# Performance work log

Measured on AMD Instinct MI355X. Metric: run time of the kernel, lower is better.

The kernel has to match this reference:

```python
"""Hybrid decoder layer with parallel head groups (Hymba-style) and adaLN conditioning.

Per layer (DEPTH layers, each with its own parameters):
  mod = silu(c) @ W_ada + b_ada -> (shift1, scale1, gate1, shift2, scale2, gate2), each (B, 1, D)
  h   = RMSNorm(x) * (1 + scale1) + shift1
  p   = h @ W_in  (one combined projection, columns split among head groups):
        [q | k | v | forget-logits] for forgetting-attention heads,
        [x_in | B | C] for short gated convolution channel groups
  A: forgetting attention (FoX): QK-RMSNorm per head, logits q.k/sqrt(d) + F[t] - F[s],
     F = cumsum(log sigmoid(w_f.x + b_f)), causal, swept in 128-query blocks over key prefixes
  B: short gated conv (LFM2): B * causal_dwconv3(C * x_in)
  x   = x + gate1 * (concat(A, B) @ W_out)
  h2  = RMSNorm(x) * (1 + scale2) + shift2
  ConvFFN: u = causal_dwconv3(h2 @ W_up); y = (silu(u_gate) * u_val) @ W_down
  x   = x + gate2 * y
Inputs: x (BATCH, SEQ, D_MODEL), c (BATCH, D_MODEL), per-layer weights with leading DEPTH axis.
Output: (BATCH, SEQ, D_MODEL).
"""
import jax, jax.numpy as jnp
from jax import lax
import numpy as np

D_MODEL = 1024
BATCH = 8
SEQ = 2048
DEPTH = 1

D_MIX = D_MODEL
HEAD_DIM = 64
ATTN_WIDTH = D_MIX // 2
ATTN_HEADS = ATTN_WIDTH // HEAD_DIM
CONV_DIM = D_MIX - ATTN_WIDTH
CONV_K = 3
D_FF = 2816
BLOCK_Q = 128
EPS = 1e-6
N_MOD = 6
IN_SPLITS = (ATTN_WIDTH, 2 * ATTN_WIDTH, 3 * ATTN_WIDTH, 3 * ATTN_WIDTH + ATTN_HEADS,
             3 * ATTN_WIDTH + ATTN_HEADS + CONV_DIM, 3 * ATTN_WIDTH + ATTN_HEADS + 2 * CONV_DIM)
D_IN = 3 * ATTN_WIDTH + ATTN_HEADS + 3 * CONV_DIM


def rmsnorm(x, g):
    xf = x.astype(jnp.float32)
    xf = xf * lax.rsqrt(jnp.mean(xf * xf, axis=-1, keepdims=True) + EPS)
    return (xf * g.astype(jnp.float32)).astype(x.dtype)


def causal_dwconv(u, w):
    s = u.shape[1]
    up = jnp.pad(u, ((0, 0), (CONV_K - 1, 0), (0, 0)))
    y = w[0] * up[:, 0:s]
    for k in range(1, CONV_K):
        y = y + w[k] * up[:, k:k + s]
    return y


def forgetting_attention(q, k, v, logf):
    b, s, h, dh = q.shape
    fcum = jnp.cumsum(logf, axis=1)
    fcum = jnp.transpose(fcum, (0, 2, 1))
    scale = 1.0 / np.sqrt(dh)
    outs = []
    for i in range(s // BLOCK_Q):
        q0, q1 = i * BLOCK_Q, (i + 1) * BLOCK_Q
        qb = q[:, q0:q1]
        kb = k[:, :q1]
        vb = v[:, :q1]
        logits = jnp.einsum('bqhd,bkhd->bhqk', qb, kb).astype(jnp.float32) * scale
        logits = logits + fcum[:, :, q0:q1, None] - fcum[:, :, None, :q1]
        q_pos = q0 + jnp.arange(BLOCK_Q)
        k_pos = jnp.arange(q1)
        causal = k_pos[None, :] <= q_pos[:, None]
        logits = jnp.where(causal[None, None], logits, -jnp.inf)
        p = jax.nn.softmax(logits, axis=-1).astype(v.dtype)
        outs.append(jnp.einsum('bhqk,bkhd->bqhd', p, vb))
    return jnp.concatenate(outs, axis=1)


def hybrid_layer(x, c_act, w_ada, b_ada, norm1_g, w_in, b_forget, q_norm_g, k_norm_g,
                 conv_mix_w, w_out, norm2_g, w_up, ffn_conv_w, w_down):
    b, s, _ = x.shape
    mod = (c_act @ w_ada + b_ada)[:, None, :]
    sh1, sc1, g1, sh2, sc2, g2 = jnp.split(mod, N_MOD, axis=-1)

    h = rmsnorm(x, norm1_g) * (1 + sc1) + sh1
    proj = h @ w_in
    q, k, v, fg, xin, bg, cg = jnp.split(proj, IN_SPLITS, axis=-1)
    q = rmsnorm(q.reshape(b, s, ATTN_HEADS, HEAD_DIM), q_norm_g)
    k = rmsnorm(k.reshape(b, s, ATTN_HEADS, HEAD_DIM), k_norm_g)
    v = v.reshape(b, s, ATTN_HEADS, HEAD_DIM)
    logf = jax.nn.log_sigmoid((fg + b_forget).astype(jnp.float32))
    attn = forgetting_attention(q, k, v, logf).reshape(b, s, ATTN_WIDTH)

    conv = bg * causal_dwconv(cg * xin, conv_mix_w)

    mixed = jnp.concatenate([attn, conv], axis=-1)
    x = x + g1 * (mixed @ w_out)

    h2 = rmsnorm(x, norm2_g) * (1 + sc2) + sh2
    u = causal_dwconv(h2 @ w_up, ffn_conv_w)
    u_gate, u_val = jnp.split(u, 2, axis=-1)
    y = (jax.nn.silu(u_gate) * u_val) @ w_down
    return x + g2 * y


def setup_inputs(seed: int = 0) -> dict:
    key = jax.random.key(seed)
    ks = jax.random.split(key, 16)
    f32 = jnp.float32
    nrm = lambda k, shape, std: jax.random.normal(k, shape, f32) * std
    return {
        "x": nrm(ks[0], (BATCH, SEQ, D_MODEL), 1.0),
        "c": nrm(ks[1], (BATCH, D_MODEL), 1.0),
        "w_ada": nrm(ks[2], (DEPTH, D_MODEL, N_MOD * D_MODEL), 0.5 * D_MODEL ** -0.5),
        "b_ada": nrm(ks[3], (DEPTH, N_MOD * D_MODEL), 0.02),
        "norm1_g": 1.0 + nrm(ks[4], (DEPTH, D_MODEL), 0.02),
        "w_in": nrm(ks[5], (DEPTH, D_MODEL, D_IN), D_MODEL ** -0.5),
        "b_forget": jax.random.uniform(ks[6], (DEPTH, ATTN_HEADS), f32, 1.0, 4.0),
        "q_norm_g": 1.0 + nrm(ks[7], (DEPTH, HEAD_DIM), 0.02),
        "k_norm_g": 1.0 + nrm(ks[8], (DEPTH, HEAD_DIM), 0.02),
        "conv_mix_w": nrm(ks[9], (DEPTH, CONV_K, CONV_DIM), CONV_K ** -0.5),
        "w_out": nrm(ks[10], (DEPTH, D_MIX, D_MODEL), D_MIX ** -0.5),
        "norm2_g": 1.0 + nrm(ks[11], (DEPTH, D_MODEL), 0.02),
        "w_up": nrm(ks[12], (DEPTH, D_MODEL, 2 * D_FF), D_MODEL ** -0.5),
        "ffn_conv_w": nrm(ks[13], (DEPTH, CONV_K, 2 * D_FF), CONV_K ** -0.5),
        "w_down": nrm(ks[14], (DEPTH, D_FF, D_MODEL), D_FF ** -0.5),
    }


def reference(x, c, w_ada, b_ada, norm1_g, w_in, b_forget, q_norm_g, k_norm_g,
              conv_mix_w, w_out, norm2_g, w_up, ffn_conv_w, w_down):
    c_act = jax.nn.silu(c)
    for l in range(DEPTH):
        x = hybrid_layer(x, c_act, w_ada[l], b_ada[l], norm1_g[l], w_in[l], b_forget[l],
                         q_norm_g[l], k_norm_g[l], conv_mix_w[l], w_out[l], norm2_g[l],
                         w_up[l], ffn_conv_w[l], w_down[l])
    return x
```

## Files before the change

### kernel.hip

```cpp
#include <hip/hip_runtime.h>
#include <hip/hip_cooperative_groups.h>
#include <cstdio>
#include <cstdint>
namespace cg = cooperative_groups;
namespace pg8 {
#define PG8_LAS __attribute__((address_space(3)))
typedef unsigned short bf16_t;
typedef short bf16x8 __attribute__((ext_vector_type(8)));
typedef float f32x4 __attribute__((ext_vector_type(4)));
typedef unsigned u32x4 __attribute__((ext_vector_type(4)));
constexpr int BM = 256, BK = 64, HALF = 128, HTB = HALF * BK * 2  , STAGE_BYTES = 8 * HTB, NXCD = 8, WGM = 8;

__host__ __device__ __forceinline__ int lds_byte(int r, int c) { const int st = (r >> 4) * 2 + (c >> 5), rr = r & 15, cc = c & 31, ob = rr * 64 + cc * 2; return st * 1024 + (ob ^ (((ob >> 9) & 1) << 5)); }
__host__ __device__ __forceinline__ void stage_rc(int b, int& R, int& C) { const int st = b / 1024, sb = b % 1024, swz = sb ^ (((sb >> 9) & 1) << 5); R = (st >> 1) * 16 + swz / 64; C = (st & 1) * 32 + (swz % 64) / 2; }
__host__ __device__ __forceinline__ int perm32(int rho) { const int n = rho >> 4, i = rho & 15; return 8 * (i >> 2) + 4 * n + (i & 3); }

struct Unit { int pm, pn; };
struct Gemm { const bf16_t* A; const bf16_t* Bt; int M, N, K; };

struct StaticOrder {
    int nM, nN, nwg, G, c;
    __host__ __device__ void init(int M, int N, int G_, int c_) { nM = M / BM; nN = N / BM; nwg = nM * nN; G = G_; c = c_; }
    __host__ __device__ bool next(int i, Unit& u) const {
        const long L = (long)i * G + c; if (L >= nwg) return false;
// ... 120 lines not shown
#undef PG8_SB
#undef PG8_STAGE
#undef PG8_LDA
#undef PG8_LDB
#undef PG8_MMA
#undef PG8_WAIT_V
#undef PG8_WAIT_L
#undef PG8_BAR
#undef PG8_SCHED
}
}
#define LAS __attribute__((address_space(3)))
typedef unsigned short bf16_t;
typedef short bf16x8 __attribute__((ext_vector_type(8)));
typedef float f32x4 __attribute__((ext_vector_type(4)));
typedef float f32x16 __attribute__((ext_vector_type(16)));
typedef unsigned u32x4 __attribute__((ext_vector_type(4)));
typedef unsigned u32x2 __attribute__((ext_vector_type(2)));
constexpr int T_ = 16384, D_ = 1024, S_ = 2048, NH = 8, DFF = 2816, DIN = 3080, NMOD = 6144, HALFC = 1408;
constexpr float EPS = 1e-6f;
constexpr float LOG2E = 1.4426950408889634f;
constexpr float C2 = 0.125f * LOG2E;
constexpr size_t MiB = 1u << 20;
constexpr size_t WS_MOD = 0, WS_BIAS2 = 256 * 1024, WS_ROWSS = 31 * MiB, WS_BAR = 640 * 1024, WS_LOGF = 1 * MiB, WS_QAUG = 2 * MiB, WS_KAUG = 4 * MiB,
    WS_WIN = 6 * MiB, WS_WOUT = 12 * MiB, WS_WUP = 14 * MiB, WS_WDOWN = 25 * MiB, WS_H = 32 * MiB, WS_Q = 64 * MiB, WS_K = 80 * MiB,
    WS_VT = 96 * MiB, WS_Z = 112 * MiB, WS_BG = 128 * MiB, WS_MIX = 144 * MiB, WS_ACT = 160 * MiB, WS_TAIL = 30 * MiB + 512 * 1024;
constexpr int LDS_BYTES = 139328;
constexpr int XCH_OFF = 131072 + 64;

struct Params {
    const float *x, *c, *w_ada, *b_ada, *n1g, *w_in, *b_f, *qg, *kg, *cmw, *w_out, *n2g, *w_up, *fcw, *w_down;
    float* out; unsigned char* ws;
};

__device__ __forceinline__ float wave_sum(float v) {
#pragma unroll
    for (int o = 1; o < 64; o <<= 1) v += __shfl_xor(v, o);
    return v;
}
__device__ __forceinline__ unsigned f2bf(float f) { unsigned u = __builtin_bit_cast(unsigned, f); return (u + 0x7fffu + ((u >> 16) & 1u)) >> 16; }
__device__ __forceinline__ float bf2f(unsigned h) { return __builtin_bit_cast(float, h << 16); }
__device__ __forceinline__ unsigned pk2(float lo, float hi) { return pg8::cvt_pk_bf16(lo, hi); }
typedef float f32x2_t __attribute__((ext_vector_type(2))); typedef __bf16 bf16x2_t __attribute__((ext_vector_type(2)));
__device__ __forceinline__ unsigned cvtpk_s(float lo, float hi) { f32x2_t v = {lo, hi}; bf16x2_t b = __builtin_convertvector(v, bf16x2_t); return __builtin_bit_cast(unsigned, b); }
__device__ __forceinline__ void unpack8(u32x4 w, float (&f)[8]) {
    f[0] = bf2f(w.x & 0xffffu); f[1] = __builtin_bit_cast(float, w.x & 0xffff0000u);
    f[2] = bf2f(w.y & 0xffffu); f[3] = __builtin_bit_cast(float, w.y & 0xffff0000u);
    f[4] = bf2f(w.z & 0xffffu); f[5] = __builtin_bit_cast(float, w.z & 0xffff0000u);
    f[6] = bf2f(w.w & 0xffffu); f[7] = __builtin_bit_cast(float, w.w & 0xffff0000u);
}
__device__ __forceinline__ u32x4 pack8(const float (&f)[8]) { u32x4 w; w.x = pk2(f[0], f[1]); w.y = pk2(f[2], f[3]); w.z = pk2(f[4], f[5]); w.w = pk2(f[6], f[7]); return w; }

__device__ __forceinline__ void transpose_item(const float* W, int N, int K, bf16_t* WT, int dstrow0, int srccol0, int k0, LAS float* scr, int lane) {
#pragma unroll 8
    for (int i = 0; i < 32; ++i) { const int kk = 2 * i + (lane >> 5); scr[kk * 33 + (lane & 31)] = W[(size_t)(k0 + kk) * N + srccol0 + (lane & 31)]; }
    asm volatile("s_waitcnt lgkmcnt(0)" ::: "memory");
    const int c = lane & 7;
#pragma unroll
    for (int j = 0; j < 4; ++j) { const int n = (lane >> 3) + 8 * j; const LAS float* s = scr + (8 * c) * 33 + n;
        u32x4 o; o.x = pk2(s[0 * 33], s[1 * 33]); o.y = pk2(s[2 * 33], s[3 * 33]); o.z = pk2(s[4 * 33], s[5 * 33]); o.w = pk2(s[6 * 33], s[7 * 33]);
        *(u32x4*)(WT + (size_t)(dstrow0 + n) * K + k0 + 8 * c) = o; }
    asm volatile("s_waitcnt lgkmcnt(0)" ::: "memory");
}
__device__ __forceinline__ int win_src(int p0) {
    const int pn = p0 >> 8, c = p0 & 255, bj = c >> 7, wc = (c & 127) >> 5;
    if (pn < 6) return (pn >> 1) * 512 + (4 * (pn & 1) + wc) * 64 + 32 * bj;
    if (pn < 10) return (bj == 0 ? 1544 : 2568) + 128 * (pn - 6) + (c & 127);
    return 2056 + 256 * (pn - 10) + c;
}
__device__ __forceinline__ int wup_src(int p0) { const int j = p0 >> 8, c = p0 & 255; return (c < 128) ? 128 * j + c : DFF + 128 * j + (c - 128); }

__device__ __forceinline__ void gemv_item(const float* W, int N, int n0, const float* bias, const LAS float* vecs, LAS float* red, float* out, int tid) {
    const int cgp = tid & 15, kg = tid >> 4;
    float acc[8][4];
#pragma unroll
    for (int b = 0; b < 8; ++b)
#pragma unroll
        for (int j = 0; j < 4; ++j) acc[b][j] = 0.f;
#pragma unroll 4
    for (int i = 0; i < 32; ++i) { const int k = kg + 32 * i; const f32x4 w = *(const f32x4*)(W + (size_t)k * N + n0 + 4 * cgp);
#pragma unroll
        for (int b = 0; b < 8; ++b) { const float v = vecs[b * 1024 + k]; acc[b][0] += v * w.x; acc[b][1] += v * w.y; acc[b][2] += v * w.z; acc[b][3] += v * w.w; } }
#pragma unroll
    for (int b = 0; b < 8; ++b) *(LAS f32x4*)(red + (kg * 8 + b) * 64 + 4 * cgp) = (f32x4){acc[b][0], acc[b][1], acc[b][2], acc[b][3]};
    __syncthreads();
    { const int b = tid >> 6, col = tid & 63; float s = 0.f;
#pragma unroll 8
      for (int g = 0; g < 32; ++g) s += red[(g * 8 + b) * 64 + col];
      out[(size_t)b * N + n0 + col] = s + (bias ? bias[n0 + col] : 0.f); }
    __syncthreads();
}

__device__ __forceinline__ void phase0(const Params& p, LAS unsigned char* lds, int tid, int lane, int wave) {
    float* mod = (float*)(p.ws + WS_MOD);
    if (blockIdx.x < 96) {
        LAS float* vecs = (LAS float*)lds; LAS float* red = (LAS float*)(lds + 32768);
        for (int i = tid; i < 8192; i += 512) { const float v = p.c[i]; vecs[i] = v / (1.f + __expf(-v)); }
        __syncthreads();
        gemv_item(p.w_ada, NMOD, 64 * blockIdx.x, p.b_ada, vecs, red, mod, tid);
    }
    LAS float* scr = (LAS float*)(lds + wave * 8704);
    constexpr int I_IN = 16 * 96, I_OUT = 16 * 32, I_UP = 16 * 176, I_DN = 44 * 32, NIT = I_IN + I_OUT + I_UP + I_DN;
    const int gw = blockIdx.x * 8 + wave, NGW = gridDim.x * 8;
    for (int it = gw; it < NIT; it += NGW) {
        int r = it;
        if (r < I_IN) { const int kb = r / 96, nb = r % 96; transpose_item(p.w_in, DIN, 1024, (bf16_t*)(p.ws + WS_WIN), 32 * nb, win_src(32 * nb), 64 * kb, scr, lane); continue; } r -= I_IN;
        if (r < I_OUT) { const int kb = r / 32, nb = r % 32; transpose_item(p.w_out, 1024, 1024, (bf16_t*)(p.ws + WS_WOUT), 32 * nb, 32 * nb, 64 * kb, scr, lane); continue; } r -= I_OUT;
        if (r < I_UP) { const int kb = r / 176, nb = r % 176; transpose_item(p.w_up, 2 * DFF, 1024, (bf16_t*)(p.ws + WS_WUP), 32 * nb, wup_src(32 * nb), 64 * kb, scr, lane); continue; } r -= I_UP;
        { const int kb = r / 32, nb = r % 32; transpose_item(p.w_down, 1024, DFF, (bf16_t*)(p.ws + WS_WDOWN), 32 * nb, 32 * nb, 64 * kb, scr, lane); }
    }
}

__device__ __forceinline__ void phase1(const Params& p, LAS unsigned char* lds, int tid, int lane, int wave) {
    const float* mod = (const float*)(p.ws + WS_MOD);
    if (blockIdx.x < 88) {
        LAS float* vecs = (LAS float*)lds; LAS float* red = (LAS float*)(lds + 32768);
        for (int i = tid; i < 8192; i += 512) vecs[i] = mod[(i >> 10) * NMOD + 3072 + (i & 1023)];
        __syncthreads();
        gemv_item(p.w_up, 2 * DFF, 64 * blockIdx.x, nullptr, vecs, red, (float*)(p.ws + WS_BIAS2), tid);
    }
    LAS float* wf = (LAS float*)lds;
    for (int i = tid; i < 8192; i += 512) { const int k = i >> 3, h = i & 7; wf[h * 1024 + k] = p.w_in[(size_t)k * DIN + 1536 + h]; }
    __syncthreads();
    bf16_t* hb = (bf16_t*)(p.ws + WS_H); float* logf = (float*)(p.ws + WS_LOGF);
    const int gw = blockIdx.x * 8 + wave, NGW = gridDim.x * 8;
    for (int row = gw; row < T_; row += NGW) {
        const int b = row >> 11; const float* xr = p.x + (size_t)row * D_; const float* mb = mod + b * NMOD;
        f32x4 v[4]; float ss = 0.f;
#pragma unroll
        for (int j = 0; j < 4; ++j) { v[j] = *(const f32x4*)(xr + 4 * lane + 256 * j); ss += (v[j].x * v[j].x + v[j].y * v[j].y) + (v[j].z * v[j].z + v[j].w * v[j].w); }
        const float rstd = rsqrtf(wave_sum(ss) * (1.f / D_) + EPS);
#pragma unroll
        for (int j = 0; j < 4; ++j) { const int col = 4 * lane + 256 * j;
            const f32x4 g = *(const f32x4*)(p.n1g + col), sc = *(const f32x4*)(mb + 1024 + col), sh = *(const f32x4*)(mb + col);
            v[j] = (v[j] * rstd) * g * (sc + 1.f) + sh;
            u32x2 w; w.x = pk2(v[j].x, v[j].y); w.y = pk2(v[j].z, v[j].w);
            *(u32x2*)(hb + (size_t)row * D_ + col) = w; }
        float fg[8];
#pragma unroll
        for (int h = 0; h < 8; ++h) { float s = 0.f;
#pragma unroll
            for (int j = 0; j < 4; ++j) { const f32x4 w = *(const LAS f32x4*)(wf + h * 1024 + 4 * lane + 256 * j); s += (v[j].x * w.x + v[j].y * w.y) + (v[j].z * w.z + v[j].w * w.w); }
            fg[h] = wave_sum(s); }
        float z = fg[0];
#pragma unroll
        for (int h = 1; h < 8; ++h) z = (lane == h) ? fg[h] : z;
        if (lane < 8) { z += p.b_f[lane]; logf[(size_t)row * 8 + lane] = fminf(z, 0.f) - log1pf(expf(-fabsf(z))); }
    }
    __syncthreads();
}

__device__ __forceinline__ void scan_item(const Params& p, LAS unsigned char* lds, int bh, int tid, int lane, int wave) {
    const float* logf = (const float*)(p.ws + WS_LOGF); const int b = bh >> 3, h = bh & 7;
    LAS float* wt = (LAS float*)lds;
    float a[4];
#pragma unroll
    for (int i = 0; i < 4; ++i) a[i] = logf[((size_t)(b * S_ + 4 * tid + i)) * 8 + h];
    a[1] += a[0]; a[2] += a[1]; a[3] += a[2];
    float sc = a[3];
#pragma unroll
    for (int o = 1; o < 64; o <<= 1) { const float y = __shfl_up(sc, o); if (lane >= o) sc += y; }
    if (lane == 63) wt[wave] = sc;
    __syncthreads();
    float off = sc - a[3];
    for (int w = 0; w < wave; ++w) off += wt[w];
    u32x4* qa = (u32x4*)(p.ws + WS_QAUG) + (size_t)bh * S_ + 4 * tid; u32x4* ka = (u32x4*)(p.ws + WS_KAUG) + (size_t)bh * S_ + 4 * tid;
#pragma unroll
    for (int i = 0; i < 4; ++i) { const float F = (off + a[i]) * LOG2E;
        const unsigned hi = f2bf(F); const float r1 = F - bf2f(hi); const unsigned mid = f2bf(r1); const float r2 = r1 - bf2f(mid); const unsigned lo = f2bf(r2);
        u32x4 q, k; q.x = hi | (mid << 16); q.y = lo | (0x3F80u << 16); q.z = 0x3F803F80u; q.w = 0u;
        k.x = 0x3F803F80u; k.y = 0x3F80u | ((hi ^ 0x8000u) << 16); k.z = (mid ^ 0x8000u) | ((lo ^ 0x8000u) << 16); k.w = 0u;
        qa[i] = q; ka[i] = k; }
    __syncthreads();
}
struct EpiIn {
    static constexpr bool PERM = true, AFTER_DRAIN = false;
    bf16_t *Q, *K, *Vt, *Z, *BG; const float *qg, *kg;
    __device__ __forceinline__ void operator()(const f32x4 (&acc)[2][2][4][2], const pg8::Unit& u, int wr, int wc, int fr, int fq) const {
        const int pn = u.pn; const int row0 = u.pm * 256 + wr * 64 + fr;
        if (pn < 4) {
            const bool isq = pn < 2; const float* g = isq ? qg : kg; bf16_t* dst = isq ? Q : K; const int head = 4 * (pn & 1) + wc; const float mul = isq ? C2 : 1.f;
            f32x4 gv[2][2];
#pragma unroll
// ... 16 lines not shown
                    for (int bj = 0; bj < 2; ++bj) { const f32x4 v0 = acc[ai][bj][m][0] * rinv * gv[bj][0], v1 = acc[ai][bj][m][1] * rinv * gv[bj][1];
                        u32x4 w; w.x = pk2(v0.x, v0.y); w.y = pk2(v0.z, v0.w); w.z = pk2(v1.x, v1.y); w.w = pk2(v1.z, v1.w);
                        *(u32x4*)(dst + row * 512 + head * 64 + 32 * bj + 8 * fq) = w; }
                }
        } else if (pn < 6) {
            const int head = 4 * (pn & 1) + wc, b = u.pm >> 3;
            bf16_t* vb = Vt + (size_t)((b * 8 + head) * 64) * S_;
#pragma unroll
            for (int ai = 0; ai < 2; ++ai)
#pragma unroll
                for (int m = 0; m < 4; ++m) { const int t = (row0 + ai * 128 + m * 16) & (S_ - 1);
                    const int tp = (t & ~15) | (((t >> 2) & 1) << 3) | (((t >> 3) & 1) << 2) | (t & 3);
#pragma unroll
                    for (int bj = 0; bj < 2; ++bj)
#pragma unroll
                        for (int n = 0; n < 2; ++n) { const f32x4 a = acc[ai][bj][m][n]; const int d = 32 * bj + 8 * fq + 4 * n;
                            vb[(unsigned)((d + 0) * S_ + tp)] = (bf16_t)f2bf(a.x); vb[(unsigned)((d + 1) * S_ + tp)] = (bf16_t)f2bf(a.y);
                            vb[(unsigned)((d + 2) * S_ + tp)] = (bf16_t)f2bf(a.z); vb[(unsigned)((d + 3) * S_ + tp)] = (bf16_t)f2bf(a.w); }
                }
        } else if (pn < 10) {
            const int ch0 = 128 * (pn - 6) + 32 * wc + 8 * fq;
#pragma unroll
            for (int ai = 0; ai < 2; ++ai)
#pragma unroll
                for (int m = 0; m < 4; ++m) { const unsigned row = (unsigned)(row0 + ai * 128 + m * 16);
                    const f32x4 v0 = acc[ai][0][m][0] * acc[ai][1][m][0], v1 = acc[ai][0][m][1] * acc[ai][1][m][1];
                    u32x4 w; w.x = pk2(v0.x, v0.y); w.y = pk2(v0.z, v0.w); w.z = pk2(v1.x, v1.y); w.w = pk2(v1.z, v1.w);
                    *(u32x4*)(Z + row * 512 + ch0) = w; }
        } else {
#pragma unroll
            for (int ai = 0; ai < 2; ++ai)
#pragma unroll
                for (int m = 0; m < 4; ++m) { const unsigned row = (unsigned)(row0 + ai * 128 + m * 16);
#pragma unroll
                    for (int bj = 0; bj < 2; ++bj) { const f32x4 v0 = acc[ai][bj][m][0], v1 = acc[ai][bj][m][1];
                        u32x4 w; w.x = pk2(v0.x, v0.y); w.y = pk2(v0.z, v0.w); w.z = pk2(v1.x, v1.y); w.w = pk2(v1.z, v1.w);
                        *(u32x4*)(BG + row * 512 + 256 * (pn - 10) + 128 * bj + 32 * wc + 8 * fq) = w; } }
        }
    }
};
struct EpiOut {
    static constexpr bool PERM = true, AFTER_DRAIN = false;
    const float* x; const float* mod; const float* n2g; float* out; bf16_t* A2; float* rowss; bf16_t* A2tail;
    __device__ __forceinline__ void operator()(const f32x4 (&acc)[2][2][4][2], const pg8::Unit& u, int wr, int wc, int fr, int fq) const {
        const int b = u.pm >> 3, colb = u.pn * 256 + wc * 32 + 8 * fq; const int row0 = u.pm * 256 + wr * 64 + fr;
        const float* mb = mod + b * NMOD;
        f32x4 g1v[2][2], gm[2][2];
#pragma unroll
        for (int bj = 0; bj < 2; ++bj)
#pragma unroll
            for (int n = 0; n < 2; ++n) { const int col = colb + 128 * bj + 4 * n; g1v[bj][n] = *(const f32x4*)(mb + 2048 + col);
                gm[bj][n] = *(const f32x4*)(n2g + col) * (*(const f32x4*)(mb + 4096 + col) + 1.f); }
#pragma unroll
        for (int ai = 0; ai < 2; ++ai)
#pragma unroll
            for (int m = 0; m < 4; ++m) { const unsigned row = (unsigned)(row0 + ai * 128 + m * 16); float ss = 0.f;
#pragma unroll
                for (int bj = 0; bj < 2; ++bj) { f32x4 x1[2];
#pragma unroll
                    for (int n = 0; n < 2; ++n) { const unsigned off = row * D_ + colb + 128 * bj + 4 * n;
                        x1[n] = *(const f32x4*)(x + off) + g1v[bj][n] * acc[ai][bj][m][n]; *(f32x4*)(out + off) = x1[n];
                        ss += (x1[n].x * x1[n].x + x1[n].y * x1[n].y) + (x1[n].z * x1[n].z + x1[n].w * x1[n].w); x1[n] = x1[n] * gm[bj][n]; }
                    u32x4 w; w.x = pk2(x1[0].x, x1[0].y); w.y = pk2(x1[0].z, x1[0].w); w.z = pk2(x1[1].x, x1[1].y); w.w = pk2(x1[1].z, x1[1].w);
                    *(u32x4*)(A2 + row * D_ + colb + 128 * bj) = w;
                    { const unsigned t = row & (S_ - 1); if (t >= 2016u) *(u32x4*)(A2tail + ((row >> 11) * 32 + (t - 2016u)) * D_ + colb + 128 * bj) = w; } }
                ss += __shfl_xor(ss, 16); ss += __shfl_xor(ss, 32);
                if (fq == 0) rowss[row * 16 + u.pn * 4 + wc] = ss; }
    }
};
struct EpiUp {
    static constexpr bool PERM = true, AFTER_DRAIN = false;
    const float* rowss; const float* bias2; bf16_t* U; int half;
    __device__ __forceinline__ void operator()(const f32x4 (&acc)[2][2][4][2], const pg8::Unit& u, int wr, int wc, int fr, int fq) const {
        const int b = u.pm >> 3; const int row0 = u.pm * 256 + wr * 64 + fr;
        f32x4 bv[2][2];
#pragma unroll
        for (int bj = 0; bj < 2; ++bj)
#pragma unroll
            for (int n = 0; n < 2; ++n) bv[bj][n] = *(const f32x4*)(bias2 + b * (2 * DFF) + bj * DFF + half * HALFC + 128 * u.pn + 32 * wc + 8 * fq + 4 * n);
#pragma unroll
        for (int ai = 0; ai < 2; ++ai)
#pragma unroll
            for (int m = 0; m < 4; ++m) { const unsigned row = (unsigned)(row0 + ai * 128 + m * 16); const f32x4 s4 = *(const f32x4*)(rowss + row * 16 + 4 * fq); float sq = (s4.x + s4.y) + (s4.z + s4.w); sq += __shfl_xor(sq, 16); sq += __shfl_xor(sq, 32);
                const float rstd = rsqrtf(sq * (1.f / D_) + EPS);
#pragma unroll
                for (int bj = 0; bj < 2; ++bj) { const f32x4 v0 = acc[ai][bj][m][0] * rstd + bv[bj][0], v1 = acc[ai][bj][m][1] * rstd + bv[bj][1];
                    u32x4 w; w.x = pk2(v0.x, v0.y); w.y = pk2(v0.z, v0.w); w.z = pk2(v1.x, v1.y); w.w = pk2(v1.z, v1.w);
                    *(u32x4*)(U + (row * DFF + 256 * u.pn + 128 * bj + 32 * wc + 8 * fq)) = w; } }
    }
};

__device__ __forceinline__ float dpp_f(float old, float src, int which) {
    const int o = __builtin_bit_cast(int, old), v = __builtin_bit_cast(int, src); int r;
    if (which == 0) r = __builtin_amdgcn_update_dpp(o, v, 0x111, 0xf, 0xf, false);
    else if (which == 1) r = __builtin_amdgcn_update_dpp(o, v, 0x112, 0xf, 0xf, false);
    else if (which == 2) r = __builtin_amdgcn_update_dpp(o, v, 0x121, 0xf, 0xf, false);
    else r = __builtin_amdgcn_update_dpp(o, v, 0x122, 0xf, 0xf, false);
    return __builtin_bit_cast(float, r);
}
struct UpOrder : pg8::StaticOrder {
    long tail_off;
    __device__ __forceinline__ long a_off(int pm, size_t) const { return pm < 64 ? ((long)((pm >> 3) * S_ + 254 * (pm & 7) - 2)) * (D_ * 2) : tail_off; }
};
struct EpiUpF {
    static constexpr bool PERM = true, AFTER_DRAIN = false;
    const float* rowss; const float* bias2; const float* fcw; bf16_t* act; LAS float* xch;
    __device__ __forceinline__ void operator()(f32x4 (&acc)[2][2][4][2], const pg8::Unit& u, int wr, int wc, int fr, int fq) const {
        if (u.pm == 64) run<true>(acc, u, wr, wc, fr, fq); else run<false>(acc, u, wr, wc, fr, fq);
    }
    template <bool tail> __device__ __forceinline__ void run(f32x4 (&acc)[2][2][4][2], const pg8::Unit& u, int wr, int wc, int fr_in, int fq_in) const {
        int fr = fr_in, fq = fq_in; asm volatile("" : "+v"(fr), "+v"(fq));
        fr &= 15; fq &= 3;
        const int pm = u.pm, pn = u.pn; const int breg = pm >> 3, ireg = pm & 7;
        const int rbase = wr * 64 + fr, colg = 32 * wc + 8 * fq, chan0 = 128 * pn + colg;
        const int tok0 = breg * S_ + 254 * ireg - 2;
        const bool zfirst = !tail && ireg == 0 && wr == 0 && fr < 2;
        float rstd[2][4];
#pragma unroll
        for (int ai = 0; ai < 2; ++ai)
#pragma unroll
// ... 2 lines not shown
                const f32x4 s4 = *(const f32x4*)(rowss + (unsigned)grow * 16 + 4 * fq); float sq = (s4.x + s4.y) + (s4.z + s4.w); sq += __shfl_xor(sq, 16); sq += __shfl_xor(sq, 32);
                rstd[ai][m] = rsqrtf(sq * (1.f / D_) + EPS);
            }
#pragma unroll
        for (int ai = 0; ai < 2; ++ai) { const float* bp = bias2 + (tail ? (4 * ai + 2 * wr + 1) : breg) * (2 * DFF) + chan0;
#pragma unroll
            for (int bj = 0; bj < 2; ++bj)
#pragma unroll
                for (int n = 0; n < 2; ++n) { const f32x4 v = acc[ai][bj][3][n] * rstd[ai][3] + *(const f32x4*)(bp + bj * DFF + 4 * n);
                    if (fr >= 14) *(LAS f32x4*)(xch + (((2 * ai + wr) * 2 + (fr - 14)) * 256 + 128 * bj + colg + 4 * n)) = v; } }
        asm volatile("s_waitcnt lgkmcnt(0)" ::: "memory"); __builtin_amdgcn_s_barrier(); asm volatile("" ::: "memory");
#pragma unroll
        for (int n = 0; n < 2; ++n) {
            const float* wp = fcw + chan0 + 4 * n;
            const f32x4 wg0 = *(const f32x4*)(wp), wg1 = *(const f32x4*)(wp + 2 * DFF), wg2 = *(const f32x4*)(wp + 4 * DFF);
            const f32x4 wv0 = *(const f32x4*)(wp + DFF), wv1 = *(const f32x4*)(wp + 3 * DFF), wv2 = *(const f32x4*)(wp + 5 * DFF);
            f32x4 bg = (f32x4){0.f, 0.f, 0.f, 0.f}, bvl = bg;
            if (!tail) { bg = *(const f32x4*)(bias2 + breg * (2 * DFF) + chan0 + 4 * n); bvl = *(const f32x4*)(bias2 + breg * (2 * DFF) + DFF + chan0 + 4 * n); }
#pragma unroll
            for (int ai = 0; ai < 2; ++ai) {
                const int slot = 2 * ai + wr - 1;
                f32x4 g14 = (f32x4){0.f, 0.f, 0.f, 0.f}, g15 = g14, v14 = g14, v15 = g14;
                if (slot >= 0) { const LAS float* xp = xch + (slot * 2) * 256 + colg + 4 * n;
                    g14 = *(const LAS f32x4*)(xp); g15 = *(const LAS f32x4*)(xp + 256); v14 = *(const LAS f32x4*)(xp + 128); v15 = *(const LAS f32x4*)(xp + 256 + 128); }
                f32x4 pg = g14, pv = g14;
#pragma unroll
                for (int m = 0; m < 4; ++m) {
                    const int r = rbase + 128 * ai + 16 * m;
                    if (tail) { const float* bp = bias2 + (4 * ai + 2 * wr + (m >> 1)) * (2 * DFF) + chan0 + 4 * n; bg = *(const f32x4*)(bp); bvl = *(const f32x4*)(bp + DFF); }
                    f32x4 cg_ = acc[ai][0][m][n] * rstd[ai][m] + bg, cv_ = acc[ai][1][m][n] * rstd[ai][m] + bvl;
                    if (ai == 0 && m == 0) { if (zfirst) { cg_ = (f32x4){0.f, 0.f, 0.f, 0.f}; cv_ = cg_; } }
                    float o[4];
#pragma unroll
                    for (int e = 0; e < 4; ++e) {
                        float o1g, o2g, o1v, o2v;
                        if (m == 0) { o1g = g15[e]; o2g = (fr == 0) ? g14[e] : g15[e]; o1v = v15[e]; o2v = (fr == 0) ? v14[e] : v15[e]; }
                        else { o1g = dpp_f(0.f, pg[e], 2); o2g = dpp_f(0.f, pg[e], 3); o1v = dpp_f(0.f, pv[e], 2); o2v = dpp_f(0.f, pv[e], 3); }
                        const float p1g = dpp_f(o1g, cg_[e], 0), p2g = dpp_f(o2g, cg_[e], 1), p1v = dpp_f(o1v, cv_[e], 0), p2v = dpp_f(o2v, cv_[e], 1);
                        const float G = wg0[e] * p2g + wg1[e] * p1g + wg2[e] * cg_[e], V = wv0[e] * p2v + wv1[e] * p1v + wv2[e] * cv_[e];
                        o[e] = G * __builtin_amdgcn_rcpf(1.f + __expf(-G)) * V;
                    }
                    pg = cg_; pv = cv_;
                    bool outv; int tg;
                    if (tail) { outv = (m & 1) != 0; tg = (r >> 5) * S_ + 2016 + (r & 31); } else { outv = r >= 2; tg = tok0 + r; }
                    if (outv) { u32x2 w; w.x = pk2(o[0], o[1]); w.y = pk2(o[2], o[3]); *(u32x2*)(act + ((unsigned)tg * DFF + chan0 + 4 * n)) = w; }
                    __builtin_amdgcn_sched_barrier(0);
                }
            }
        }
    }
};
struct EpiDown {
    static constexpr bool PERM = true, AFTER_DRAIN = false;
    const float* mod; float* out;
    __device__ __forceinline__ void operator()(const f32x4 (&acc)[2][2][4][2], const pg8::Unit& u, int wr, int wc, int fr, int fq) const {
        const int b = u.pm >> 3, colb = u.pn * 256 + wc * 32 + 8 * fq; const int row0 = u.pm * 256 + wr * 64 + fr;
        const float* mb = mod + b * NMOD + 5120;
        f32x4 g2v[2][2];
#pragma unroll
        for (int bj = 0; bj < 2; ++bj)
#pragma unroll
            for (int n = 0; n < 2; ++n) g2v[bj][n] = *(const f32x4*)(mb + colb + 128 * bj + 4 * n);
#pragma unroll
        for (int ai = 0; ai < 2; ++ai)
#pragma unroll
            for (int m = 0; m < 4; ++m) { const unsigned row = (unsigned)(row0 + ai * 128 + m * 16);
#pragma unroll
                for (int bj = 0; bj < 2; ++bj)
#pragma unroll
                    for (int n = 0; n < 2; ++n) { float* q = out + row * D_ + colb + 128 * bj + 4 * n; *(f32x4*)q = *(const f32x4*)q + g2v[bj][n] * acc[ai][bj][m][n]; } }
    }
};

__device__ __forceinline__ int crow(int r, int hi) { return (r & 3) + 8 * (r >> 2) + 4 * hi; }
constexpr int AB_K = 0, AB_V = 9216, AB_A = 18432, ABUF = 19456, A_LW = 2 * ABUF;
__device__ __forceinline__ void attn_unit(const Params& p, LAS unsigned char* lds, int bh, int qb, float mshift, int tid, int lane, int wave) {
    const int r32 = lane & 31, hi = lane >> 5, b = bh >> 3, h = bh & 7;
    const bf16_t* Qg = (const bf16_t*)(p.ws + WS_Q); const bf16_t* Kg = (const bf16_t*)(p.ws + WS_K); const bf16_t* Vg = (const bf16_t*)(p.ws + WS_VT);
    const u32x4* qaug = (const u32x4*)(p.ws + WS_QAUG) + (size_t)bh * S_; const u32x4* kaug = (const u32x4*)(p.ws + WS_KAUG) + (size_t)bh * S_;
    bf16_t* mix = (bf16_t*)(p.ws + WS_MIX);
    const int q_rel = 32 * wave + r32, tq = 256 * qb + q_rel;
    bf16x8 qr[4], qa;
    { const bf16_t* qp = Qg + ((size_t)(b * S_ + tq)) * 512 + h * 64 + 8 * hi;
#pragma unroll
      for (int d0 = 0; d0 < 4; ++d0) qr[d0] = *(const bf16x8*)(qp + 16 * d0);
      u32x4 t = qaug[tq]; if (hi) t = (u32x4){0u, 0u, 0u, 0u}; qa = __builtin_bit_cast(bf16x8, t); }
    f32x16 o[2]; float lsum = 0.f;
#pragma unroll
    for (int i = 0; i < 16; ++i) { o[0][i] = 0.f; o[1][i] = 0.f; }
    const int NT = 4 * (qb + 1);
    const int srow = tid >> 3, sch = tid & 7;
    const bf16_t* kp = Kg + ((size_t)(b * S_ + srow)) * 512 + h * 64 + 8 * sch;
    const bf16_t* vp = Vg + ((size_t)(bh * 64 + srow)) * S_ + 8 * sch;
    u32x4 kreg = *(const u32x4*)kp, vreg = *(const u32x4*)vp, areg = (u32x4){0u, 0u, 0u, 0u};
    if (tid < 64) areg = kaug[tid];
    { LAS unsigned char* bb = lds; *(LAS u32x4*)(bb + AB_K + srow * 144 + sch * 16) = kreg; *(LAS u32x4*)(bb + AB_V + srow * 144 + sch * 16) = vreg; if (tid < 64) *(LAS u32x4*)(bb + AB_A + tid * 16) = areg; }
    __syncthreads();
    for (int j = 0; j < NT; ++j) {
        const bool more = (j + 1 < NT);
        if (more) { kreg = *(const u32x4*)(kp + (size_t)(j + 1) * 64 * 512); vreg = *(const u32x4*)(vp + (j + 1) * 64); if (tid < 64) areg = kaug[(j + 1) * 64 + tid]; }
        const LAS unsigned char* bb = lds + (j & 1) * ABUF;
        const int jb = j - 4 * qb;
#pragma unroll
        for (int kh = 0; kh < 2; ++kh) {
            if (jb >= 0 && 64 * jb + 32 * kh > 32 * wave + 31) continue;
            f32x16 C;
#pragma unroll
            for (int i = 0; i < 16; ++i) C[i] = -mshift;
            const LAS unsigned char* kr = bb + AB_K + (32 * kh + r32) * 144 + hi * 16;
#pragma unroll
            for (int d0 = 0; d0 < 4; ++d0) { const bf16x8 a = *(const LAS bf16x8*)(kr + d0 * 32); C = __builtin_amdgcn_mfma_f32_32x32x16_bf16(a, qr[d0], C, 0, 0, 0); }
            { u32x4 t = *(const LAS u32x4*)(bb + AB_A + (32 * kh + r32) * 16); if (hi) t = (u32x4){0u, 0u, 0u, 0u};
              C = __builtin_amdgcn_mfma_f32_32x32x16_bf16(__builtin_bit_cast(bf16x8, t), qa, C, 0, 0, 0); }
            if (jb >= 0) {
#pragma unroll
                for (int i = 0; i < 16; ++i) { const int kv = 64 * jb + 32 * kh + crow(i, hi); if (kv > q_rel) C[i] = -INFINITY; }
            }
#pragma unroll
            for (int i = 0; i < 16; ++i) { C[i] = __builtin_amdgcn_exp2f(C[i]); lsum += C[i]; }
#pragma unroll
            for (int s = 0; s < 2; ++s) {
                u32x4 pw; pw.x = cvtpk_s(C[8 * s + 0], C[8 * s + 1]); pw.y = cvtpk_s(C[8 * s + 2], C[8 * s + 3]); pw.z = cvtpk_s(C[8 * s + 4], C[8 * s + 5]); pw.w = cvtpk_s(C[8 * s + 6], C[8 * s + 7]);
                const bf16x8 pa = __builtin_bit_cast(bf16x8, pw);
// ... 99 lines not shown
            __builtin_amdgcn_fence(__ATOMIC_ACQUIRE, "agent");
            xb_add(&bar[XB_XGEN(b.x)], 1u);
            asm volatile("s_waitcnt vmcnt(0)" ::: "memory");
        } else {
            XB_SPIN(xb_ld(&bar[XB_XGEN(b.x)]) == gen, bar);
            __builtin_amdgcn_fence(__ATOMIC_ACQUIRE, "agent");
            asm volatile("s_waitcnt vmcnt(0)" ::: "memory");
        }
    }
    __syncthreads();
}

__device__ __forceinline__ const void* ldarg(int byteoff) { const void* r;
    asm volatile("s_load_dwordx2 %0, %1, %2\n\ts_waitcnt lgkmcnt(0)" : "=s"(r) : "s"(__builtin_amdgcn_kernarg_segment_ptr()), "i"(byteoff) : "memory"); return r; }
#define LDA(i) ((const float*)ldarg(8 * (i)))
#define GASF __attribute__((address_space(1)))
__device__ __forceinline__ Params load_params() {
    unsigned long long v0, v1, v2, v3, v4, v5, v6, v7, v8, v9, v10, v11, v12, v13, v14, v15, v16;
    asm volatile("s_load_dwordx2 %0, %17, 0\n\ts_load_dwordx2 %1, %17, 8\n\ts_load_dwordx2 %2, %17, 16\n\ts_load_dwordx2 %3, %17, 24\n\ts_load_dwordx2 %4, %17, 32\n\ts_load_dwordx2 %5, %17, 40\n\t"
                 "s_load_dwordx2 %6, %17, 48\n\ts_load_dwordx2 %7, %17, 56\n\ts_load_dwordx2 %8, %17, 64\n\ts_load_dwordx2 %9, %17, 72\n\ts_load_dwordx2 %10, %17, 80\n\ts_load_dwordx2 %11, %17, 88\n\t"
                 "s_load_dwordx2 %12, %17, 96\n\ts_load_dwordx2 %13, %17, 104\n\ts_load_dwordx2 %14, %17, 112\n\ts_load_dwordx2 %15, %17, 120\n\ts_load_dwordx2 %16, %17, 128\n\ts_waitcnt lgkmcnt(0)"
                 : "=&s"(v0), "=&s"(v1), "=&s"(v2), "=&s"(v3), "=&s"(v4), "=&s"(v5), "=&s"(v6), "=&s"(v7), "=&s"(v8), "=&s"(v9),
                   "=&s"(v10), "=&s"(v11), "=&s"(v12), "=&s"(v13), "=&s"(v14), "=&s"(v15), "=&s"(v16)
                 : "s"(__builtin_amdgcn_kernarg_segment_ptr()) : "memory");
#define GP(v) ((const float*)(GASF const float*)(v))
    Params q; q.x = GP(v0); q.c = GP(v1); q.w_ada = GP(v2); q.b_ada = GP(v3); q.n1g = GP(v4); q.w_in = GP(v5); q.b_f = GP(v6); q.qg = GP(v7); q.kg = GP(v8); q.cmw = GP(v9);
    q.w_out = GP(v10); q.n2g = GP(v11); q.w_up = GP(v12); q.fcw = GP(v13); q.w_down = GP(v14); q.out = (float*)(GASF float*)(v15); q.ws = (unsigned char*)(GASF unsigned char*)(v16);
    return q; }
#ifndef PH
#define PH 255
#endif
#ifndef PROBE_DUP
#define PROBE_DUP 0
#endif
#ifndef LAST_PHASE
#define LAST_PHASE 99
#endif
__global__ void __launch_bounds__(512, 2) hymba_mega(Params p_arg) {
    extern __shared__ __attribute__((aligned(16))) unsigned char lds_raw[];
    cg::grid_group grid = cg::this_grid();
    LAS unsigned char* lds = (LAS unsigned char*)lds_raw;
    const int tid = threadIdx.x, lane = tid & 63, wave = __builtin_amdgcn_readfirstlane(tid >> 6);
    const int G = gridDim.x, bx = blockIdx.x;
    if (p_arg.ws == nullptr) grid.sync();
    if (tid < 2) ((volatile LAS unsigned*)(lds + 131072))[tid] = 0u;
    __syncthreads();
    const XcdBarrier xbar = xcd_barrier_post((unsigned*)((unsigned char*)(GASF unsigned char*)(unsigned long long)ldarg(8 * 16) + WS_BAR), (volatile LAS unsigned*)(lds + 131072));
#define GSYNC() xcd_barrier(xbar)

#if PH & 1
    { const Params p = load_params(); phase0(p, lds, tid, lane, wave); }
#endif
    GSYNC();
#if PH & 2
    { const Params p = load_params(); phase1(p, lds, tid, lane, wave); }
#endif
    GSYNC();
#if PH & 4
    {
        const Params p = load_params();
        if (bx < 64) scan_item(p, lds, bx, tid, lane, wave);
        pg8::Gemm g{(const bf16_t*)(p.ws + WS_H), (const bf16_t*)(p.ws + WS_WIN), T_, 3072, 1024}; pg8::StaticOrder S; S.init(T_, 3072, G, bx);
        EpiIn E{(bf16_t*)(p.ws + WS_Q), (bf16_t*)(p.ws + WS_K), (bf16_t*)(p.ws + WS_VT), (bf16_t*)(p.ws + WS_Z), (bf16_t*)(p.ws + WS_BG), p.qg, p.kg};
        pg8::gemm_phase<EpiIn, pg8::StaticOrder, true, true>(lds, g, S, E);
    }
#endif
    GSYNC();
#if PH & 8
    { const Params p = load_params(); phase3(p, lds, tid, lane, wave); }
#endif
    GSYNC();
#if PH & 16
    {
        const Params p = load_params();
        pg8::Gemm g{(const bf16_t*)(p.ws + WS_MIX), (const bf16_t*)(p.ws + WS_WOUT), T_, 1024, 1024}; pg8::StaticOrder S; S.init(T_, 1024, G, bx);
        EpiOut E{p.x, (const float*)(p.ws + WS_MOD), p.n2g, p.out, (bf16_t*)(p.ws + WS_H), (float*)(p.ws + WS_ROWSS), (bf16_t*)(p.ws + WS_TAIL)};
        pg8::gemm_phase<EpiOut, pg8::StaticOrder, true, true>(lds, g, S, E);
#if PROBE_DUP == 7
        GSYNC();
        pg8::gemm_phase<EpiOut, pg8::StaticOrder, true, true>(lds, g, S, E);
#endif
    }
#endif
    GSYNC();
#if PH & 32
    {
        const Params p = load_params();
        pg8::Gemm g{(const bf16_t*)(p.ws + WS_H), (const bf16_t*)(p.ws + WS_WUP), 65 * 256, 2 * DFF, 1024};
        UpOrder S; S.init(65 * 256, 2 * DFF, G, bx); S.tail_off = (long)WS_TAIL - (long)WS_H;
        EpiUpF E{(const float*)(p.ws + WS_ROWSS), (const float*)(p.ws + WS_BIAS2), p.fcw, (bf16_t*)(p.ws + WS_ACT), (LAS float*)(lds + XCH_OFF)};
        pg8::gemm_phase<EpiUpF, UpOrder, true, true>(lds, g, S, E);
    }
#endif
    GSYNC();
#if PH & 128
    {
        const Params p = load_params();
        pg8::Gemm g{(const bf16_t*)(p.ws + WS_ACT), (const bf16_t*)(p.ws + WS_WDOWN), T_, 1024, DFF}; pg8::StaticOrder S; S.init(T_, 1024, G, bx);
        EpiDown E{(const float*)(p.ws + WS_MOD), p.out};
        pg8::gemm_phase<EpiDown, pg8::StaticOrder, true, true>(lds, g, S, E);
    }
#endif
}

extern "C" void kernel_launch(void* const* d_in, const int* in_sizes, int n_in, void* d_out, int out_size, void* d_ws, size_t ws_size, hipStream_t stream) {
    static int grid = 0;
    if (grid == 0) {
        int dev = 0, cus = 0, per_cu = 0;
        hipGetDevice(&dev); hipDeviceGetAttribute(&cus, hipDeviceAttributeMultiprocessorCount, dev);
        if (hipFuncSetAttribute((const void*)hymba_mega, hipFuncAttributeMaxDynamicSharedMemorySize, LDS_BYTES) != hipSuccess) fprintf(stderr, "hipFuncSetAttribute failed\n");
        if (hipOccupancyMaxActiveBlocksPerMultiprocessor(&per_cu, (const void*)hymba_mega, 512, LDS_BYTES) != hipSuccess || per_cu < 1) { fprintf(stderr, "occupancy query: %d\n", per_cu); per_cu = 1; }
        (void)hipGetLastError();
        grid = cus > 0 ? cus : 256;
    }
    Params p{};
    p.x = (const float*)d_in[0]; p.c = (const float*)d_in[1]; p.w_ada = (const float*)d_in[2]; p.b_ada = (const float*)d_in[3]; p.n1g = (const float*)d_in[4];
    p.w_in = (const float*)d_in[5]; p.b_f = (const float*)d_in[6]; p.qg = (const float*)d_in[7]; p.kg = (const float*)d_in[8]; p.cmw = (const float*)d_in[9];
    p.w_out = (const float*)d_in[10]; p.n2g = (const float*)d_in[11]; p.w_up = (const float*)d_in[12]; p.fcw = (const float*)d_in[13]; p.w_down = (const float*)d_in[14];
    p.out = (float*)d_out; p.ws = (unsigned char*)d_ws;
    (void)hipMemsetAsync((unsigned char*)d_ws + WS_BAR, 0, 16384, stream);
    void* args[] = {&p};
    hipError_t e = hipLaunchCooperativeKernel((const void*)hymba_mega, dim3(grid), dim3(512), args, LDS_BYTES, stream);
    if (e != hipSuccess) fprintf(stderr, "cooperative launch failed: %s (grid %d)\n", hipGetErrorString(e), grid);
}
```

Before: 621.1 us.

## Rebalance weight transposes and adaLN GEMVs across phases, prefetch epilogue residual loads

```diff
diff --git a/kernel.hip b/kernel.hip
--- a/kernel.hip
+++ b/kernel.hip
@@ -196,8 +196,12 @@
 __device__ __forceinline__ u32x4 pack8(const float (&f)[8]) { u32x4 w; w.x = pk2(f[0], f[1]); w.y = pk2(f[2], f[3]); w.z = pk2(f[4], f[5]); w.w = pk2(f[6], f[7]); return w; }
 
 __device__ __forceinline__ void transpose_item(const float* W, int N, int K, bf16_t* WT, int dstrow0, int srccol0, int k0, LAS float* scr, int lane) {
-#pragma unroll 8
-    for (int i = 0; i < 32; ++i) { const int kk = 2 * i + (lane >> 5); scr[kk * 33 + (lane & 31)] = W[(size_t)(k0 + kk) * N + srccol0 + (lane & 31)]; }
+    float tv[32];
+    { const float* wp = W + (size_t)(k0 + (lane >> 5)) * N + srccol0 + (lane & 31);
+#pragma unroll
+      for (int i = 0; i < 32; ++i) tv[i] = wp[(size_t)(2 * i) * N]; }
+#pragma unroll
+    for (int i = 0; i < 32; ++i) scr[(2 * i + (lane >> 5)) * 33 + (lane & 31)] = tv[i];
     asm volatile("s_waitcnt lgkmcnt(0)" ::: "memory");
     const int c = lane & 7;
 #pragma unroll
@@ -215,38 +219,30 @@
 __device__ __forceinline__ int wup_src(int p0) { const int j = p0 >> 8, c = p0 & 255; return (c < 128) ? 128 * j + c : DFF + 128 * j + (c - 128); }
 
 __device__ __forceinline__ void gemv_item(const float* W, int N, int n0, const float* bias, const LAS float* vecs, LAS float* red, float* out, int tid) {
-    const int cgp = tid & 15, kg = tid >> 4;
+    const int cgp = tid & 7, kg = tid >> 3;
     float acc[8][4];
 #pragma unroll
     for (int b = 0; b < 8; ++b)
 #pragma unroll
         for (int j = 0; j < 4; ++j) acc[b][j] = 0.f;
 #pragma unroll 4
-    for (int i = 0; i < 32; ++i) { const int k = kg + 32 * i; const f32x4 w = *(const f32x4*)(W + (size_t)k * N + n0 + 4 * cgp);
+    for (int i = 0; i < 16; ++i) { const int k = kg + 64 * i; const f32x4 w = *(const f32x4*)(W + (size_t)k * N + n0 + 4 * cgp);
 #pragma unroll
         for (int b = 0; b < 8; ++b) { const float v = vecs[b * 1024 + k]; acc[b][0] += v * w.x; acc[b][1] += v * w.y; acc[b][2] += v * w.z; acc[b][3] += v * w.w; } }
 #pragma unroll
-    for (int b = 0; b < 8; ++b) *(LAS f32x4*)(red + (kg * 8 + b) * 64 + 4 * cgp) = (f32x4){acc[b][0], acc[b][1], acc[b][2], acc[b][3]};
-    __syncthreads();
-    { const int b = tid >> 6, col = tid & 63; float s = 0.f;
+    for (int b = 0; b < 8; ++b) *(LAS f32x4*)(red + (kg * 8 + b) * 32 + 4 * cgp) = (f32x4){acc[b][0], acc[b][1], acc[b][2], acc[b][3]};
+    __syncthreads();
+    if (tid < 256) { const int b = tid >> 5, col = tid & 31; float s = 0.f;
 #pragma unroll 8
-      for (int g = 0; g < 32; ++g) s += red[(g * 8 + b) * 64 + col];
+      for (int g = 0; g < 64; ++g) s += red[(g * 8 + b) * 32 + col];
       out[(size_t)b * N + n0 + col] = s + (bias ? bias[n0 + col] : 0.f); }
     __syncthreads();
 }
 
-__device__ __forceinline__ void phase0(const Params& p, LAS unsigned char* lds, int tid, int lane, int wave) {
-    float* mod = (float*)(p.ws + WS_MOD);
-    if (blockIdx.x < 96) {
-        LAS float* vecs = (LAS float*)lds; LAS float* red = (LAS float*)(lds + 32768);
-        for (int i = tid; i < 8192; i += 512) { const float v = p.c[i]; vecs[i] = v / (1.f + __expf(-v)); }
-        __syncthreads();
-        gemv_item(p.w_ada, NMOD, 64 * blockIdx.x, p.b_ada, vecs, red, mod, tid);
-    }
+__device__ __forceinline__ void transposes(const Params& p, LAS unsigned char* lds, int it_begin, int it_end, int gw, int NGW, int lane, int wave) {
     LAS float* scr = (LAS float*)(lds + wave * 8704);
-    constexpr int I_IN = 16 * 96, I_OUT = 16 * 32, I_UP = 16 * 176, I_DN = 44 * 32, NIT = I_IN + I_OUT + I_UP + I_DN;
-    const int gw = blockIdx.x * 8 + wave, NGW = gridDim.x * 8;
-    for (int it = gw; it < NIT; it += NGW) {
+    constexpr int I_IN = 16 * 96, I_OUT = 16 * 32, I_UP = 16 * 176;
+    for (int it = it_begin + gw; it < it_end; it += NGW) {
         int r = it;
         if (r < I_IN) { const int kb = r / 96, nb = r % 96; transpose_item(p.w_in, DIN, 1024, (bf16_t*)(p.ws + WS_WIN), 32 * nb, win_src(32 * nb), 64 * kb, scr, lane); continue; } r -= I_IN;
         if (r < I_OUT) { const int kb = r / 32, nb = r % 32; transpose_item(p.w_out, 1024, 1024, (bf16_t*)(p.ws + WS_WOUT), 32 * nb, 32 * nb, 64 * kb, scr, lane); continue; } r -= I_OUT;
@@ -254,25 +250,47 @@
         { const int kb = r / 32, nb = r % 32; transpose_item(p.w_down, 1024, DFF, (bf16_t*)(p.ws + WS_WDOWN), 32 * nb, 32 * nb, 64 * kb, scr, lane); }
     }
 }
+constexpr int NIT_IN = 16 * 96, NIT_ALL = 16 * 96 + 16 * 32 + 16 * 176 + 44 * 32;
+__device__ __forceinline__ void phase0(const Params& p, LAS unsigned char* lds, int tid, int lane, int wave) {
+    float* mod = (float*)(p.ws + WS_MOD);
+    const int ngemv = gridDim.x > 192 ? 192 : gridDim.x;
+    if (blockIdx.x < ngemv) {
+        LAS float* vecs = (LAS float*)lds; LAS float* red = (LAS float*)(lds + 32768);
+        for (int i = tid; i < 8192; i += 512) { const float v = p.c[i]; vecs[i] = v / (1.f + __expf(-v)); }
+        __syncthreads();
+        for (int it = blockIdx.x; it < 192; it += ngemv) gemv_item(p.w_ada, NMOD, 32 * it, p.b_ada, vecs, red, mod, tid);
+    } else {
+        transposes(p, lds, 0, NIT_IN, (blockIdx.x - 192) * 8 + wave, (gridDim.x - 192) * 8, lane, wave);
+    }
+}
 
 __device__ __forceinline__ void phase1(const Params& p, LAS unsigned char* lds, int tid, int lane, int wave) {
     const float* mod = (const float*)(p.ws + WS_MOD);
-    if (blockIdx.x < 88) {
+    if (blockIdx.x < 176) {
         LAS float* vecs = (LAS float*)lds; LAS float* red = (LAS float*)(lds + 32768);
         for (int i = tid; i < 8192; i += 512) vecs[i] = mod[(i >> 10) * NMOD + 3072 + (i & 1023)];
         __syncthreads();
-        gemv_item(p.w_up, 2 * DFF, 64 * blockIdx.x, nullptr, vecs, red, (float*)(p.ws + WS_BIAS2), tid);
-    }
+        for (int it = blockIdx.x; it < 176; it += gridDim.x) gemv_item(p.w_up, 2 * DFF, 32 * it, nullptr, vecs, red, (float*)(p.ws + WS_BIAS2), tid);
+    }
+    transposes(p, lds, gridDim.x > 192 ? NIT_IN : 0, NIT_ALL, blockIdx.x * 8 + wave, gridDim.x * 8, lane, wave);
+    __syncthreads();
     LAS float* wf = (LAS float*)lds;
     for (int i = tid; i < 8192; i += 512) { const int k = i >> 3, h = i & 7; wf[h * 1024 + k] = p.w_in[(size_t)k * DIN + 1536 + h]; }
     __syncthreads();
     bf16_t* hb = (bf16_t*)(p.ws + WS_H); float* logf = (float*)(p.ws + WS_LOGF);
     const int gw = blockIdx.x * 8 + wave, NGW = gridDim.x * 8;
+    f32x4 vn[4];
+    if (gw < T_) {
+#pragma unroll
+        for (int j = 0; j < 4; ++j) vn[j] = *(const f32x4*)(p.x + (size_t)gw * D_ + 4 * lane + 256 * j); }
     for (int row = gw; row < T_; row += NGW) {
-        const int b = row >> 11; const float* xr = p.x + (size_t)row * D_; const float* mb = mod + b * NMOD;
+        const int b = row >> 11; const float* mb = mod + b * NMOD;
         f32x4 v[4]; float ss = 0.f;
 #pragma unroll
-        for (int j = 0; j < 4; ++j) { v[j] = *(const f32x4*)(xr + 4 * lane + 256 * j); ss += (v[j].x * v[j].x + v[j].y * v[j].y) + (v[j].z * v[j].z + v[j].w * v[j].w); }
+        for (int j = 0; j < 4; ++j) { v[j] = vn[j]; ss += (v[j].x * v[j].x + v[j].y * v[j].y) + (v[j].z * v[j].z + v[j].w * v[j].w); }
+        if (row + NGW < T_) {
+#pragma unroll
+            for (int j = 0; j < 4; ++j) vn[j] = *(const f32x4*)(p.x + (size_t)(row + NGW) * D_ + 4 * lane + 256 * j); }
         const float rstd = rsqrtf(wave_sum(ss) * (1.f / D_) + EPS);
 #pragma unroll
         for (int j = 0; j < 4; ++j) { const int col = 4 * lane + 256 * j;
@@ -395,20 +413,29 @@
             for (int n = 0; n < 2; ++n) { const int col = colb + 128 * bj + 4 * n; g1v[bj][n] = *(const f32x4*)(mb + 2048 + col);
                 gm[bj][n] = *(const f32x4*)(n2g + col) * (*(const f32x4*)(mb + 4096 + col) + 1.f); }
 #pragma unroll
-        for (int ai = 0; ai < 2; ++ai)
+        for (int ai = 0; ai < 2; ++ai) {
+            f32x4 xv[4][2][2];
+#pragma unroll
+            for (int m = 0; m < 4; ++m)
+#pragma unroll
+                for (int bj = 0; bj < 2; ++bj)
+#pragma unroll
+                    for (int n = 0; n < 2; ++n) xv[m][bj][n] = *(const f32x4*)(x + ((unsigned)(row0 + ai * 128 + m * 16) * D_ + colb + 128 * bj + 4 * n));
 #pragma unroll
             for (int m = 0; m < 4; ++m) { const unsigned row = (unsigned)(row0 + ai * 128 + m * 16); float ss = 0.f;
 #pragma unroll
                 for (int bj = 0; bj < 2; ++bj) { f32x4 x1[2];
 #pragma unroll
                     for (int n = 0; n < 2; ++n) { const unsigned off = row * D_ + colb + 128 * bj + 4 * n;
-                        x1[n] = *(const f32x4*)(x + off) + g1v[bj][n] * acc[ai][bj][m][n]; *(f32x4*)(out + off) = x1[n];
+                        x1[n] = xv[m][bj][n] + g1v[bj][n] * acc[ai][bj][m][n]; *(f32x4*)(out + off) = x1[n];
                         ss += (x1[n].x * x1[n].x + x1[n].y * x1[n].y) + (x1[n].z * x1[n].z + x1[n].w * x1[n].w); x1[n] = x1[n] * gm[bj][n]; }
                     u32x4 w; w.x = pk2(x1[0].x, x1[0].y); w.y = pk2(x1[0].z, x1[0].w); w.z = pk2(x1[1].x, x1[1].y); w.w = pk2(x1[1].z, x1[1].w);
                     *(u32x4*)(A2 + row * D_ + colb + 128 * bj) = w;
                     { const unsigned t = row & (S_ - 1); if (t >= 2016u) *(u32x4*)(A2tail + ((row >> 11) * 32 + (t - 2016u)) * D_ + colb + 128 * bj) = w; } }
                 ss += __shfl_xor(ss, 16); ss += __shfl_xor(ss, 32);
                 if (fq == 0) rowss[row * 16 + u.pn * 4 + wc] = ss; }
+            asm volatile("" ::: "memory");
+        }
     }
 };
 struct EpiUp {
@@ -517,7 +544,7 @@
 };
 struct EpiDown {
     static constexpr bool PERM = true, AFTER_DRAIN = false;
-    const float* mod; float* out;
+    const float* mod; float* out; float* dst;
     __device__ __forceinline__ void operator()(const f32x4 (&acc)[2][2][4][2], const pg8::Unit& u, int wr, int wc, int fr, int fq) const {
         const int b = u.pm >> 3, colb = u.pn * 256 + wc * 32 + 8 * fq; const int row0 = u.pm * 256 + wr * 64 + fr;
         const float* mb = mod + b * NMOD + 5120;
@@ -527,13 +554,22 @@
 #pragma unroll
             for (int n = 0; n < 2; ++n) g2v[bj][n] = *(const f32x4*)(mb + colb + 128 * bj + 4 * n);
 #pragma unroll
-        for (int ai = 0; ai < 2; ++ai)
+        for (int ai = 0; ai < 2; ++ai) {
+            f32x4 xv[4][2][2];
+#pragma unroll
+            for (int m = 0; m < 4; ++m)
+#pragma unroll
+                for (int bj = 0; bj < 2; ++bj)
+#pragma unroll
+                    for (int n = 0; n < 2; ++n) xv[m][bj][n] = *(const f32x4*)(out + ((unsigned)(row0 + ai * 128 + m * 16) * D_ + colb + 128 * bj + 4 * n));
 #pragma unroll
             for (int m = 0; m < 4; ++m) { const unsigned row = (unsigned)(row0 + ai * 128 + m * 16);
 #pragma unroll
                 for (int bj = 0; bj < 2; ++bj)
 #pragma unroll
-                    for (int n = 0; n < 2; ++n) { float* q = out + row * D_ + colb + 128 * bj + 4 * n; *(f32x4*)q = *(const f32x4*)q + g2v[bj][n] * acc[ai][bj][m][n]; } }
+                    for (int n = 0; n < 2; ++n) { const unsigned o_ = row * D_ + colb + 128 * bj + 4 * n; *(f32x4*)(dst + o_) = xv[m][bj][n] + g2v[bj][n] * acc[ai][bj][m][n]; } }
+            asm volatile("" ::: "memory");
+        }
     }
 };
 
@@ -739,10 +775,19 @@
     { const Params p = load_params(); phase0(p, lds, tid, lane, wave); }
 #endif
     GSYNC();
+#if PROBE_DUP == 1
+    { const Params p = load_params(); phase0(p, lds, tid, lane, wave); } GSYNC();
+#endif
+#if PROBE_DUP == 9
+    GSYNC(); GSYNC(); GSYNC(); GSYNC(); GSYNC(); GSYNC(); GSYNC(); GSYNC(); GSYNC(); GSYNC();
+#endif
 #if PH & 2
     { const Params p = load_params(); phase1(p, lds, tid, lane, wave); }
 #endif
     GSYNC();
+#if PROBE_DUP == 2
+    { const Params p = load_params(); phase1(p, lds, tid, lane, wave); } GSYNC();
+#endif
 #if PH & 4
     {
         const Params p = load_params();
@@ -777,6 +822,10 @@
         UpOrder S; S.init(65 * 256, 2 * DFF, G, bx); S.tail_off = (long)WS_TAIL - (long)WS_H;
         EpiUpF E{(const float*)(p.ws + WS_ROWSS), (const float*)(p.ws + WS_BIAS2), p.fcw, (bf16_t*)(p.ws + WS_ACT), (LAS float*)(lds + XCH_OFF)};
         pg8::gemm_phase<EpiUpF, UpOrder, true, true>(lds, g, S, E);
+#if PROBE_DUP == 5
+        GSYNC();
+        pg8::gemm_phase<EpiUpF, UpOrder, true, true>(lds, g, S, E);
+#endif
     }
 #endif
     GSYNC();
@@ -784,7 +833,11 @@
     {
         const Params p = load_params();
         pg8::Gemm g{(const bf16_t*)(p.ws + WS_ACT), (const bf16_t*)(p.ws + WS_WDOWN), T_, 1024, DFF}; pg8::StaticOrder S; S.init(T_, 1024, G, bx);
-        EpiDown E{(const float*)(p.ws + WS_MOD), p.out};
+#if PROBE_DUP == 8
+        { EpiDown E0{(const float*)(p.ws + WS_MOD), p.out, (float*)(p.ws + WS_Q)};
+          pg8::gemm_phase<EpiDown, pg8::StaticOrder, true, true>(lds, g, S, E0); GSYNC(); }
+#endif
+        EpiDown E{(const float*)(p.ws + WS_MOD), p.out, p.out};
         pg8::gemm_phase<EpiDown, pg8::StaticOrder, true, true>(lds, g, S, E);
     }
 #endif
```

New measurement: 612.7 us. About the same (-1.3%).
